# Optimization experiments

Measured on AMD Instinct MI355X. Metric: run time of the kernel, lower is better.

The kernel has to match this reference:

```python
import math
import jax
import jax.numpy as jnp
from jax import lax

D_MODEL = 1024
BATCH = 32
SEQ = 2048
DEPTH = 1
DEC_BATCH = 8
DEC_SEQ = 16
PAST_LEN = 4096

CHUNK = 64
Q_BLOCK = 128
DIFF_HEADS = 8
DIFF_HEAD_DIM = 64
DIFF_V_DIM = 2 * DIFF_HEAD_DIM
MLA_HEADS = 16
MLA_NOPE_DIM = 64
MLA_ROPE_DIM = 32
MLA_V_DIM = 64
MLA_Q_LORA = 256
MLA_KV_LORA = 256
D_FF = 4 * D_MODEL
NUM_BUCKETS = 32
MAX_DISTANCE = 128
ROPE_THETA = 10000.0
EPS = 1e-6
NEG_INF = -1e30

DIFF_QK_W = DIFF_HEADS * 2 * DIFF_HEAD_DIM
DIFF_V_W = DIFF_HEADS * DIFF_V_DIM
IN_COLS = 2 * DIFF_QK_W + DIFF_V_W + MLA_Q_LORA + MLA_KV_LORA + MLA_ROPE_DIM + 2 * D_MODEL


def _in_splits():
    sizes = (DIFF_QK_W, DIFF_QK_W, DIFF_V_W, MLA_Q_LORA, MLA_KV_LORA, MLA_ROPE_DIM, D_MODEL, D_MODEL)
    out, acc = [], 0
    for s in sizes[:-1]:
        acc += s
        out.append(acc)
    return tuple(out)


def _rmsnorm(x, g):
    xf = x.astype(jnp.float32)
    y = xf * lax.rsqrt(jnp.mean(xf * xf, axis=-1, keepdims=True) + EPS) * g.astype(jnp.float32)
    return y.astype(x.dtype)


def _rope(x, pos):
    r = x.shape[-1]
    half = r // 2
    inv = jnp.power(ROPE_THETA, -jnp.arange(half, dtype=jnp.float32) * 2.0 / r)
    ang = pos.astype(jnp.float32)[:, None] * inv[None, :]
    ang = ang.reshape((ang.shape[0],) + (1,) * (x.ndim - 3) + (half,))
    cos, sin = jnp.cos(ang), jnp.sin(ang)
    xf = x.astype(jnp.float32)
    x1, x2 = xf[..., :half], xf[..., half:]
    return jnp.concatenate([x1 * cos - x2 * sin, x2 * cos + x1 * sin], axis=-1).astype(x.dtype)


def _t5_bias(q_pos, k_pos, table):
    rel = k_pos[None, :] - q_pos[:, None]
    half = NUM_BUCKETS // 2
    max_exact = half // 2
    n = jnp.abs(rel)
    nf = jnp.maximum(n, max_exact).astype(jnp.float32)
    large = max_exact + (jnp.log(nf / max_exact) / math.log(MAX_DISTANCE / max_exact)
                         * (half - max_exact)).astype(jnp.int32)
    large = jnp.minimum(large, half - 1)
    bucket = jnp.where(rel > 0, half, 0) + jnp.where(n < max_exact, n, large)
    return jnp.transpose(table[bucket].astype(jnp.float32), (2, 0, 1))


def _chunk_mask(q_pos, k_pos):
    return (k_pos // CHUNK)[None, :] <= (q_pos // CHUNK)[:, None]


def _sweep_queries(fn, qs, q_pos):
    t = q_pos.shape[0]
    if t <= Q_BLOCK:
        return fn(*qs, q_pos)
    nb = t // Q_BLOCK

    def to_blocks(a):
        return jnp.moveaxis(a.reshape((a.shape[0], nb, Q_BLOCK) + a.shape[2:]), 1, 0)

    out = lax.map(lambda args: fn(*args[0], args[1]),
                  (tuple(to_blocks(a) for a in qs), q_pos.reshape(nb, Q_BLOCK)))
    out = jnp.moveaxis(out, 0, 1)
    return out.reshape((out.shape[0], t) + out.shape[3:])


def _diff_attention(q, k_all, v_all, q_pos, k_pos, rel_bias, lam, subln, lambda_init):
    b, kl = k_all.shape[0], k_all.shape[1]
    k = k_all.reshape(b, kl, DIFF_HEADS, 2, DIFF_HEAD_DIM)
    scale = DIFF_HEAD_DIM ** -0.5

    def block(qb, qp):
        s = jnp.einsum('bqhnd,bkhnd->bnhqk', qb, k).astype(jnp.float32) * scale
        s = s + _t5_bias(qp, k_pos, rel_bias)[None, None]
        s = jnp.where(_chunk_mask(qp, k_pos)[None, None, None], s, NEG_INF)
        p = jax.nn.softmax(s, axis=-1)
        a = (p[:, 0] - lam * p[:, 1]).astype(v_all.dtype)
        return jnp.einsum('bhqk,bkhe->bqhe', a, v_all)

    o = _sweep_queries(block, (q,), q_pos)
    return _rmsnorm(o, subln) * (1.0 - lambda_init)


def _mla_attention(q_lat, q_rope, ckv_all, kr_all, q_pos, k_pos):
    scale = (MLA_NOPE_DIM + MLA_ROPE_DIM) ** -0.5

    def block(ql, qr, qp):
        s = (jnp.einsum('bqhc,bkc->bhqk', ql, ckv_all)
             + jnp.einsum('bqhr,bkr->bhqk', qr, kr_all)).astype(jnp.float32) * scale
        s = jnp.where(_chunk_mask(qp, k_pos)[None, None], s, NEG_INF)
        p = jax.nn.softmax(s, axis=-1).astype(ckv_all.dtype)
        return jnp.einsum('bhqk,bkc->bqhc', p, ckv_all)

    return _sweep_queries(block, (q_lat, q_rope), q_pos)


def _layer(x, q_pos, k_pos, past, layer_idx, rel_bias, norm_mix, w_in, lam_q1, lam_k1, lam_q2, lam_k2,
           diff_subln, mla_q_norm, mla_w_uq, mla_kv_norm, mla_w_uk, mla_w_uv, w_o_diff, w_o_mla, w_out,
           norm_mlp, w_up, w_down):
    b, t, _ = x.shape
    h = _rmsnorm(x, norm_mix)
    z = jnp.einsum('btd,dc->btc', h, w_in)
    q_d, k_d, v_d, c_q, c_kv, k_r, g_d, g_m = jnp.split(z, _in_splits(), axis=-1)

    k_new = k_d.reshape(b, t, DIFF_HEADS, 2 * DIFF_HEAD_DIM)
    v_new = v_d.reshape(b, t, DIFF_HEADS, DIFF_V_DIM)
    ckv_new = _rmsnorm(c_kv, mla_kv_norm)
    kr_new = _rope(k_r, q_pos)
    if past is None:
        k_all, v_all, ckv_all, kr_all = k_new, v_new, ckv_new, kr_new
    else:
        k_all = jnp.concatenate([past[0], k_new], axis=1)
        v_all = jnp.concatenate([past[1], v_new], axis=1)
        ckv_all = jnp.concatenate([past[2], ckv_new], axis=1)
        kr_all = jnp.concatenate([past[3], kr_new], axis=1)

    lambda_init = 0.8 - 0.6 * math.exp(-0.3 * layer_idx)
    lam = (jnp.exp(jnp.sum(lam_q1.astype(jnp.float32) * lam_k1.astype(jnp.float32)))
           - jnp.exp(jnp.sum(lam_q2.astype(jnp.float32) * lam_k2.astype(jnp.float32))) + lambda_init)
    q = q_d.reshape(b, t, DIFF_HEADS, 2, DIFF_HEAD_DIM)
    diff_out = _diff_attention(q, k_all, v_all, q_pos, k_pos, rel_bias, lam, diff_subln, lambda_init)

    cq = _rmsnorm(c_q, mla_q_norm)
    qm = jnp.einsum('btc,chd->bthd', cq, mla_w_uq)
    q_nope, q_rope = qm[..., :MLA_NOPE_DIM], _rope(qm[..., MLA_NOPE_DIM:], q_pos)
    q_lat = jnp.einsum('bthd,chd->bthc', q_nope, mla_w_uk)
    o_lat = _mla_attention(q_lat, q_rope, ckv_all, kr_all, q_pos, k_pos)
    mla_out = jnp.einsum('bthc,chd->bthd', o_lat, mla_w_uv)

    o_d = jnp.einsum('bthe,hed->btd', diff_out, w_o_diff)
    o_m = jnp.einsum('bthe,hed->btd', mla_out, w_o_mla)
    merged = jax.nn.sigmoid(g_d) * o_d + jax.nn.sigmoid(g_m) * o_m
    x = x + jnp.einsum('btd,de->bte', merged, w_out)

    u = jax.nn.relu(jnp.einsum('btd,df->btf', _rmsnorm(x, norm_mlp), w_up))
    x = x + jnp.einsum('btf,fd->btd', u * u, w_down)
    return x, (k_new, v_new, ckv_new, kr_new)


def setup_inputs(seed: int = 0) -> dict:
    key = jax.random.key(seed)
    ks = jax.random.split(key, 32)

    def nrm(k, shape, scale):
        return jax.random.normal(k, shape, dtype=jnp.float32) * scale

    def gain(k, shape):
        return 1.0 + nrm(k, shape, 0.05)

    L = DEPTH
    return {
        'x_prompt': nrm(ks[0], (BATCH, SEQ, D_MODEL), 1.0),
        'x_sample': nrm(ks[1], (DEC_BATCH, DEC_SEQ, D_MODEL), 1.0),
        'cache_diff_k': nrm(ks[2], (L, DEC_BATCH, PAST_LEN, DIFF_HEADS, 2 * DIFF_HEAD_DIM), 1.0),
        'cache_diff_v': nrm(ks[3], (L, DEC_BATCH, PAST_LEN, DIFF_HEADS, DIFF_V_DIM), 1.0),
        'cache_mla_ckv': nrm(ks[4], (L, DEC_BATCH, PAST_LEN, MLA_KV_LORA), 1.0),
        'cache_mla_krope': nrm(ks[5], (L, DEC_BATCH, PAST_LEN, MLA_ROPE_DIM), 1.0),
        'rel_bias': nrm(ks[6], (NUM_BUCKETS, DIFF_HEADS), 0.5),
        'norm_mix': gain(ks[7], (L, D_MODEL)),
        'w_in': nrm(ks[8], (L, D_MODEL, IN_COLS), D_MODEL ** -0.5),
        'lam_q1': nrm(ks[9], (L, DIFF_HEAD_DIM), 0.1),
        'lam_k1': nrm(ks[10], (L, DIFF_HEAD_DIM), 0.1),
        'lam_q2': nrm(ks[11], (L, DIFF_HEAD_DIM), 0.1),
        'lam_k2': nrm(ks[12], (L, DIFF_HEAD_DIM), 0.1),
        'diff_subln': gain(ks[13], (L, DIFF_V_DIM)),
        'mla_q_norm': gain(ks[14], (L, MLA_Q_LORA)),
        'mla_w_uq': nrm(ks[15], (L, MLA_Q_LORA, MLA_HEADS, MLA_NOPE_DIM + MLA_ROPE_DIM), MLA_Q_LORA ** -0.5),
        'mla_kv_norm': gain(ks[16], (L, MLA_KV_LORA)),
        'mla_w_uk': nrm(ks[17], (L, MLA_KV_LORA, MLA_HEADS, MLA_NOPE_DIM), MLA_KV_LORA ** -0.5),
        'mla_w_uv': nrm(ks[18], (L, MLA_KV_LORA, MLA_HEADS, MLA_V_DIM), MLA_KV_LORA ** -0.5),
        'w_o_diff': nrm(ks[19], (L, DIFF_HEADS, DIFF_V_DIM, D_MODEL), DIFF_V_W ** -0.5),
        'w_o_mla': nrm(ks[20], (L, MLA_HEADS, MLA_V_DIM, D_MODEL), (MLA_HEADS * MLA_V_DIM) ** -0.5),
        'w_out': nrm(ks[21], (L, D_MODEL, D_MODEL), D_MODEL ** -0.5),
        'norm_mlp': gain(ks[22], (L, D_MODEL)),
        'w_up': nrm(ks[23], (L, D_MODEL, D_FF), D_MODEL ** -0.5),
        'w_down': nrm(ks[24], (L, D_FF, D_MODEL), D_FF ** -0.5),
        'norm_final': gain(ks[25], (D_MODEL,)),
    }


def reference(x_prompt, x_sample, cache_diff_k, cache_diff_v, cache_mla_ckv, cache_mla_krope, rel_bias,
              norm_mix, w_in, lam_q1, lam_k1, lam_q2, lam_k2, diff_subln, mla_q_norm, mla_w_uq, mla_kv_norm,
              mla_w_uk, mla_w_uv, w_o_diff, w_o_mla, w_out, norm_mlp, w_up, w_down, norm_final):
    past_len = cache_diff_k.shape[2]
    pos_p = jnp.arange(x_prompt.shape[1], dtype=jnp.int32)
    pos_s = past_len + jnp.arange(x_sample.shape[1], dtype=jnp.int32)
    kpos_s = jnp.arange(past_len + x_sample.shape[1], dtype=jnp.int32)

    xp, xs = x_prompt, x_sample
    rows_p, rows_s = [], []
    for l in range(DEPTH):
        lw = (norm_mix[l], w_in[l], lam_q1[l], lam_k1[l], lam_q2[l], lam_k2[l], diff_subln[l], mla_q_norm[l],
              mla_w_uq[l], mla_kv_norm[l], mla_w_uk[l], mla_w_uv[l], w_o_diff[l], w_o_mla[l], w_out[l],
              norm_mlp[l], w_up[l], w_down[l])
        xp, rp = _layer(xp, pos_p, pos_p, None, l, rel_bias, *lw)
        past = (cache_diff_k[l], cache_diff_v[l], cache_mla_ckv[l], cache_mla_krope[l])
        xs, rs = _layer(xs, pos_s, kpos_s, past, l, rel_bias, *lw)
        rows_p.append(rp)
        rows_s.append(rs)

    y_prompt = _rmsnorm(xp, norm_final)
    y_sample = _rmsnorm(xs, norm_final)
    new_diff_k_prompt = jnp.stack([r[0] for r in rows_p])
    new_diff_v_prompt = jnp.stack([r[1] for r in rows_p])
    new_mla_ckv_prompt = jnp.stack([r[2] for r in rows_p])
    new_mla_krope_prompt = jnp.stack([r[3] for r in rows_p])
    new_diff_k_sample = jnp.stack([r[0] for r in rows_s])
    new_diff_v_sample = jnp.stack([r[1] for r in rows_s])
    new_mla_ckv_sample = jnp.stack([r[2] for r in rows_s])
    new_mla_krope_sample = jnp.stack([r[3] for r in rows_s])
    return (y_prompt, y_sample, new_diff_k_prompt, new_diff_v_prompt, new_mla_ckv_prompt, new_mla_krope_prompt,
            new_diff_k_sample, new_diff_v_sample, new_mla_ckv_sample, new_mla_krope_sample)
```

## Files before the change

### kernel.hip

```cpp
#include <hip/hip_runtime.h>
#include <hip/hip_cooperative_groups.h>
#include <cstdio>
#include <cstdint>
namespace cg = cooperative_groups;
namespace pg8 {
#define PG8_LAS __attribute__((address_space(3)))
typedef unsigned short bf16_t;
typedef short bf16x8 __attribute__((ext_vector_type(8)));
typedef float f32x4 __attribute__((ext_vector_type(4)));
typedef unsigned u32x4 __attribute__((ext_vector_type(4)));
constexpr int BM = 256, BK = 64, HALF = 128, HTB = HALF * BK * 2  , STAGE_BYTES = 8 * HTB, NXCD = 8, WGM = 8;

__host__ __device__ __forceinline__ int lds_byte(int r, int c) { const int st = (r >> 4) * 2 + (c >> 5), rr = r & 15, cc = c & 31, ob = rr * 64 + cc * 2; return st * 1024 + (ob ^ (((ob >> 9) & 1) << 5)); }
__host__ __device__ __forceinline__ void stage_rc(int b, int& R, int& C) { const int st = b / 1024, sb = b % 1024, swz = sb ^ (((sb >> 9) & 1) << 5); R = (st >> 1) * 16 + swz / 64; C = (st & 1) * 32 + (swz % 64) / 2; }
__host__ __device__ __forceinline__ int perm32(int rho) { const int n = rho >> 4, i = rho & 15; return 8 * (i >> 2) + 4 * n + (i & 3); }

struct Unit { int pm, pn; };
struct Gemm { const bf16_t* A; const bf16_t* Bt; int M, N, K, ld; };

struct StaticOrder {
    int nM, nN, nwg, G, c;
    __host__ __device__ void init(int M, int N, int G_, int c_) { nM = M / BM; nN = N / BM; nwg = nM * nN; G = G_; c = c_; }
    __host__ __device__ bool next(int i, Unit& u) const {
        const long L = (long)i * G + c; if (L >= nwg) return false;
// ... 117 lines not shown
    if constexpr (Epi::AFTER_DRAIN) { E.fused(acc, cur, wr, wc, fr, fq, lds, wid, lane); S.done(cur); }
#undef PG8_SA
#undef PG8_SB
#undef PG8_STAGE
#undef PG8_LDA
#undef PG8_LDB
#undef PG8_MMA
#undef PG8_WAIT_V
#undef PG8_WAIT_L
#undef PG8_BAR
#undef PG8_SCHED
}
}

#define LAS __attribute__((address_space(3)))
typedef unsigned short bf16;
typedef float f32x4 __attribute__((ext_vector_type(4)));
typedef float f32x2 __attribute__((ext_vector_type(2)));
typedef float f32x16 __attribute__((ext_vector_type(16)));
typedef short bf16x8 __attribute__((ext_vector_type(8)));
typedef short s16x4 __attribute__((ext_vector_type(4)));
typedef unsigned u32x4 __attribute__((ext_vector_type(4)));
typedef unsigned u32x2 __attribute__((ext_vector_type(2)));

constexpr int DM = 1024, NB = 32, TS = 2048, SB = 8, ST = 16, PAST = 4096;
constexpr int NPG = 2;
constexpr int RG = NB * TS / NPG;
constexpr int GBATCH = NB / NPG;
constexpr int NGRP = NPG + 1;
constexpr int NIN = 5888;
constexpr float LOG2E = 1.4426950408889634f;
constexpr float EPSN = 1e-6f;
constexpr int NSPLIT = 4;
constexpr int CACHE_ROWS = SB * PAST;

constexpr size_t O_YP = 0, O_YS = 67108864, O_KDP = 67239936, O_VDP = 134348800, O_CKVP = 201457664, O_KRP = 218234880,
                 O_KDS = 220332032, O_VDS = 220463104, O_CKVS = 220594176, O_KRS = 220626944;
constexpr size_t MiB = 1u << 20;
constexpr size_t WS_TAB = 0;
constexpr size_t WS_ROPE = 8192;
constexpr size_t WS_WIN = 1 * MiB;
constexpr size_t WS_WUQ = WS_WIN + (size_t)NIN * 1024 * 2;
constexpr size_t WS_WUKV = WS_WUQ + 1536 * 256 * 2;
constexpr size_t WS_WOD = WS_WUKV + 2048 * 256 * 2;
constexpr size_t WS_WOM = WS_WOD + 2 * MiB;
constexpr size_t WS_WOUT = WS_WOM + 2 * MiB;
constexpr size_t WS_WUP = WS_WOUT + 2 * MiB;
constexpr size_t WS_WDN = WS_WUP + 8 * MiB;
constexpr size_t WS_WEND = WS_WDN + 8 * MiB;
constexpr size_t WS_SAMP = 37 * MiB;
constexpr size_t WS_PART = 44 * MiB;
constexpr size_t WS_PO_D = WS_PART, WS_PO_M = WS_PART + 8 * MiB, WS_PM = WS_PART + 12 * MiB, WS_PL = WS_PM + 131072;
constexpr size_t WS_PROMPT = 58 * MiB;
constexpr size_t GRP_BYTES_PER_ROW = 27720;
constexpr size_t WS_NEED = WS_PROMPT + (size_t)RG * GRP_BYTES_PER_ROW;
static_assert(WS_WEND <= WS_SAMP && WS_SAMP + 256 * GRP_BYTES_PER_ROW <= WS_PART && WS_PL + 131072 <= WS_PROMPT, "ws map");
constexpr size_t C_KDC = 0, C_VDC = 64 * MiB, C_KNC = 128 * MiB, C_VMC = 192 * MiB, C_CKVC = 256 * MiB, C_KRC = 272 * MiB;

struct Args { const float* in[26]; float* out; unsigned char* ws; int pad0, pad1; };

struct Grp {
    const float* x; float* y; float* okd; float* ovd; float* ockv; float* okr;
    int nvalid, ntiles, sample;
    bf16 *QD, *KD, *VD, *QN, *U, *XN, *QR, *KN, *VM, *GD, *GM, *DO, *MO, *CQ, *CKV, *KR; float* ZS; float* SSQ;
};
__device__ __forceinline__ Grp make_grp(const Args& a, int g) {
    Grp G; unsigned char* base; size_t RC;
    if (g == 0) {
        G.x = a.in[1]; G.y = a.out + O_YS; G.okd = a.out + O_KDS; G.ovd = a.out + O_VDS; G.ockv = a.out + O_CKVS; G.okr = a.out + O_KRS;
        G.nvalid = SB * ST; G.ntiles = 1; G.sample = 1; base = a.ws + WS_SAMP; RC = 256;
    } else {
        const size_t r0 = (size_t)(g - 1) * RG;
        G.x = a.in[0] + r0 * 1024; G.y = a.out + O_YP + r0 * 1024; G.okd = a.out + O_KDP + r0 * 1024; G.ovd = a.out + O_VDP + r0 * 1024;
        G.ockv = a.out + O_CKVP + r0 * 256; G.okr = a.out + O_KRP + r0 * 32;
        G.nvalid = RG; G.ntiles = RG / 256; G.sample = 0; base = a.ws + WS_PROMPT; RC = RG;
    }
    G.QD = (bf16*)(base); G.KD = (bf16*)(base + RC * 2048); G.VD = (bf16*)(base + RC * 4096); G.QN = (bf16*)(base + RC * 6144); G.U = (bf16*)base;
    G.XN = (bf16*)(base + RC * 8192); G.QR = (bf16*)(base + RC * 10240); G.KN = (bf16*)(base + RC * 11264); G.VM = (bf16*)(base + RC * 13312);
    G.GD = (bf16*)(base + RC * 15360); G.GM = (bf16*)(base + RC * 17408); G.DO = (bf16*)(base + RC * 19456); G.MO = (bf16*)(base + RC * 21504);
    G.ZS = (float*)(base + RC * 23552); G.CQ = (bf16*)(base + RC * 26624); G.CKV = (bf16*)(base + RC * 27136); G.KR = (bf16*)(base + RC * 27648); G.SSQ = (float*)(base + RC * 27712);
    return G;
}

template <int M> __device__ __forceinline__ float swz_xor(float v) { return __int_as_float(__builtin_amdgcn_ds_swizzle(__float_as_int(v), 0x1F | (M << 10))); }
__device__ __forceinline__ float half_sum32(float v) { v += swz_xor<1>(v); v += swz_xor<2>(v); v += swz_xor<4>(v); v += swz_xor<8>(v); v += swz_xor<16>(v); return v; }
__device__ __forceinline__ float wave_sum(float v) {
    v = half_sum32(v);
    auto rr = __builtin_amdgcn_permlane32_swap(__float_as_uint(v), __float_as_uint(v), false, false);
    return __uint_as_float(rr[0]) + __uint_as_float(rr[1]);
}
typedef __bf16 bf16x2_hw __attribute__((ext_vector_type(2)));
__device__ __forceinline__ unsigned pk2(float lo, float hi) { f32x2 v = {lo, hi}; bf16x2_hw b = __builtin_convertvector(v, bf16x2_hw); return __builtin_bit_cast(unsigned, b); }
__device__ __forceinline__ unsigned f2bf(float f) { return pk2(f, 0.f) & 0xffffu; }
__device__ __forceinline__ float bflo(unsigned w) { return __builtin_bit_cast(float, w << 16); }
__device__ __forceinline__ float bfhi(unsigned w) { return __builtin_bit_cast(float, w & 0xffff0000u); }
__device__ __forceinline__ void st_bf4(bf16* p, f32x4 v) { u32x2 w; w.x = pk2(v[0], v[1]); w.y = pk2(v[2], v[3]); *(u32x2*)p = w; }
__device__ __forceinline__ f32x4 ld_bf4(const bf16* p) { const u32x2 w = *(const u32x2*)p; return (f32x4){bflo(w.x), bfhi(w.x), bflo(w.y), bfhi(w.y)}; }
__device__ __forceinline__ float sigm(float x) { return 1.f / (1.f + __expf(-x)); }

#define EPI_LOOP(BODY) \
    _Pragma("unroll") for (int ai = 0; ai < 2; ++ai) _Pragma("unroll") for (int m = 0; m < 4; ++m) { const int row = u.pm * 256 + ai * 128 + wr * 64 + m * 16 + fr; const size_t rw = (size_t)row; (void)rw; \
    _Pragma("unroll") for (int bj = 0; bj < 2; ++bj) _Pragma("unroll") for (int n = 0; n < 2; ++n) { const int cl = bj * 128 + wc * 32 + n * 16 + 4 * fq; const f32x4 v = acc[ai][bj][m][n]; BODY } asm volatile("" ::: "memory"); }

#define EPI_LOOP_P(...) \
    _Pragma("unroll") for (int ai = 0; ai < 2; ++ai) _Pragma("unroll") for (int m = 0; m < 4; ++m) { const int row = u.pm * 256 + ai * 128 + wr * 64 + m * 16 + fr; const size_t rw = (size_t)row; (void)rw; \
    _Pragma("unroll") for (int bj = 0; bj < 2; ++bj) { const int cl = bj * 128 + wc * 32 + 8 * fq; const f32x4 v0 = acc[ai][bj][m][0], v1 = acc[ai][bj][m][1]; __VA_ARGS__ } asm volatile("" ::: "memory"); }
__device__ __forceinline__ void st_bf8(bf16* p, f32x4 a, f32x4 b) { u32x4 w; w.x = pk2(a[0], a[1]); w.y = pk2(a[2], a[3]); w.z = pk2(b[0], b[1]); w.w = pk2(b[2], b[3]); *(u32x4*)p = w; }
__device__ __forceinline__ void ld_bf8(const bf16* p, f32x4& a, f32x4& b) { const u32x4 w = *(const u32x4*)p; a = (f32x4){bflo(w.x), bfhi(w.x), bflo(w.y), bfhi(w.y)}; b = (f32x4){bflo(w.z), bfhi(w.z), bflo(w.w), bfhi(w.w)}; }
__device__ __forceinline__ f32x4 sigm4(f32x4 v) { return (f32x4){sigm(v[0]), sigm(v[1]), sigm(v[2]), sigm(v[3])}; }
typedef const f32x4 (&AccRef)[2][2][4][2];

struct EpiIn {
    static constexpr bool PERM = true, AFTER_DRAIN = false;
    bf16 *QD, *KD, *VD, *GD, *GM; float *ZS, *okd, *ovd; int nvalid; float qs;
    __device__ __forceinline__ void operator()(AccRef acc, const pg8::Unit& u, int wr, int wc, int fr, int fq) const {
        const int t = u.pn;
        if (t < 4) { const int c0 = t * 256; EPI_LOOP_P( st_bf8(QD + rw * 1024 + c0 + cl, v0 * qs, v1 * qs); ) }
        else if (t < 8) { const int c0 = (t - 4) * 256; EPI_LOOP_P( st_bf8(KD + rw * 1024 + c0 + cl, v0, v1); if (row < nvalid) { float* o = okd + rw * 1024 + c0 + cl; *(f32x4*)o = v0; *(f32x4*)(o + 4) = v1; } ) }
        else if (t < 12) { const int c0 = (t - 8) * 256; EPI_LOOP_P( st_bf8(VD + rw * 1024 + c0 + cl, v0, v1); if (row < nvalid) { float* o = ovd + rw * 1024 + c0 + cl; *(f32x4*)o = v0; *(f32x4*)(o + 4) = v1; } ) }
        else if (t < 15) { const int c0 = (t - 12) * 256; EPI_LOOP_P( float* o = ZS + rw * 768 + c0 + cl; *(f32x4*)o = v0; *(f32x4*)(o + 4) = v1; ) }
        else if (t < 19) { const int c0 = (t - 15) * 256; EPI_LOOP_P( st_bf8(GD + rw * 1024 + c0 + cl, sigm4(v0), sigm4(v1)); ) }
        else { const int c0 = (t - 19) * 256; EPI_LOOP_P( st_bf8(GM + rw * 1024 + c0 + cl, sigm4(v0), sigm4(v1)); ) }
    }
};
struct EpiQ {
    static constexpr bool PERM = false, AFTER_DRAIN = false;
    bf16 *QN, *QR; const float* rope; int sample; float qs;
    __device__ __forceinline__ void operator()(AccRef acc, const pg8::Unit& u, int wr, int wc, int fr, int fq) const {
        const int t = u.pn;
        if (t < 4) { const int c0 = t * 256; EPI_LOOP( st_bf4(QN + rw * 1024 + c0 + cl, v * qs); ) }
        else {
            const int c0 = (t - 4) * 256;
#pragma unroll
// ... 172 lines not shown
        ((u32x2*)(G.CKV + (size_t)r * 256))[lane] = (u32x2){pk2(o2[0], o2[1]), pk2(o2[2], o2[3])};
        if (r < G.nvalid) ((f32x4*)(G.ockv + (size_t)r * 256))[lane] = o2;
        if (lane < 16) {
            const int pos = G.sample ? (PAST + (r & (ST - 1))) : (r & (TS - 1));
            const float x1 = z[512 + lane], x2 = z[512 + 16 + lane];
            const f32x2 cs = *(const f32x2*)(rope + (size_t)pos * 32 + 2 * lane);
            const float a = x1 * cs[0] - x2 * cs[1], b = x2 * cs[0] + x1 * cs[1];
            G.KR[(size_t)r * 32 + lane] = (bf16)f2bf(a); G.KR[(size_t)r * 32 + 16 + lane] = (bf16)f2bf(b);
            if (r < G.nvalid) { G.okr[(size_t)r * 32 + lane] = a; G.okr[(size_t)r * 32 + 16 + lane] = b; }
        }
    }
}

__device__ __forceinline__ void tr_item(const float* W, int K, int N, bf16* WT, int k0, int n0, int drow0, LAS float* scr, int lane, const float* kgain = nullptr) {
#pragma unroll 8
    for (int i = 0; i < 32; ++i) { const int kk = 2 * i + (lane >> 5); const float gk = kgain ? kgain[k0 + kk] : 1.f; scr[kk * 33 + (lane & 31)] = W[(size_t)(k0 + kk) * N + n0 + (lane & 31)] * gk; }
    asm volatile("s_waitcnt lgkmcnt(0)" ::: "memory");
    const int c = lane & 7;
#pragma unroll
    for (int j = 0; j < 4; ++j) { const int n = (lane >> 3) + 8 * j; const LAS float* s = scr + (8 * c) * 33 + n;
        u32x4 o; o.x = pk2(s[0 * 33], s[1 * 33]); o.y = pk2(s[2 * 33], s[3 * 33]); o.z = pk2(s[4 * 33], s[5 * 33]); o.w = pk2(s[6 * 33], s[7 * 33]);
        *(u32x4*)(WT + (size_t)(drow0 + n) * K + k0 + 8 * c) = o; }
    asm volatile("s_waitcnt lgkmcnt(0)" ::: "memory");
}
__device__ __forceinline__ int map_in(int n0) {
    if (n0 < 3616) return n0;
    if (n0 < 4640) return n0 - 3616 + 3840;
    return n0 - 4640 + 4864;
}
__device__ __forceinline__ int map_uq(int n0) { const int hh = n0 / 96, d0 = n0 % 96; return d0 < 64 ? hh * 64 + d0 : 1024 + hh * 32 + (d0 - 64); }
__device__ __forceinline__ void cvt8(const float* src, bf16* dst, size_t n8, size_t gt, size_t ngt) {
    for (size_t i = gt; i < n8; i += ngt) { const f32x4 a = ((const f32x4*)src)[2 * i], b = ((const f32x4*)src)[2 * i + 1];
        ((u32x4*)dst)[i] = (u32x4){pk2(a[0], a[1]), pk2(a[2], a[3]), pk2(b[0], b[1]), pk2(b[2], b[3])}; }
}
__device__ __forceinline__ void phase_prologue(const Args& a, LAS unsigned char* lds, int gw, int ngw, int lane, int wave) {
    unsigned char* ws = a.ws;
    LAS float* scr = (LAS float*)(lds + wave * 16384);
    constexpr int I_IN = 16 * 177, I_UQ = 4 * 48, I_UK = 4 * 32, I_UV = 4 * 32, I_O = 16 * 32, I_UP = 16 * 128, I_DN = 64 * 32;
    constexpr int NITEMS = I_IN + I_UQ + I_UK + I_UV + 3 * I_O + I_UP + I_DN;
    for (int it = gw; it < NITEMS; it += ngw) {
        int r = it;
        if (r < I_IN) { const int kb = r / 177, nb = r % 177; tr_item(a.in[8], 1024, 5664, (bf16*)(ws + WS_WIN), 64 * kb, 32 * nb, map_in(32 * nb), scr, lane); continue; } r -= I_IN;
        if (r < I_UQ) { const int kb = r / 48, nb = r % 48; tr_item(a.in[15], 256, 1536, (bf16*)(ws + WS_WUQ), 64 * kb, 32 * nb, map_uq(32 * nb), scr, lane); continue; } r -= I_UQ;
        if (r < I_UK) { const int kb = r / 32, nb = r % 32; tr_item(a.in[17], 256, 1024, (bf16*)(ws + WS_WUKV), 64 * kb, 32 * nb, 32 * nb, scr, lane); continue; } r -= I_UK;
        if (r < I_UV) { const int kb = r / 32, nb = r % 32; tr_item(a.in[18], 256, 1024, (bf16*)(ws + WS_WUKV), 64 * kb, 32 * nb, 1024 + 32 * nb, scr, lane); continue; } r -= I_UV;
        if (r < I_O) { const int kb = r / 32, nb = r % 32; tr_item(a.in[19], 1024, 1024, (bf16*)(ws + WS_WOD), 64 * kb, 32 * nb, 32 * nb, scr, lane); continue; } r -= I_O;
        if (r < I_O) { const int kb = r / 32, nb = r % 32; tr_item(a.in[20], 1024, 1024, (bf16*)(ws + WS_WOM), 64 * kb, 32 * nb, 32 * nb, scr, lane); continue; } r -= I_O;
        if (r < I_O) { const int kb = r / 32, nb = r % 32; tr_item(a.in[21], 1024, 1024, (bf16*)(ws + WS_WOUT), 64 * kb, 32 * nb, 32 * nb, scr, lane); continue; } r -= I_O;
        if (r < I_UP) { const int kb = r / 128, nb = r % 128; tr_item(a.in[23], 1024, 4096, (bf16*)(ws + WS_WUP), 64 * kb, 32 * nb, 32 * nb, scr, lane, a.in[22]); continue; } r -= I_UP;
        { const int kb = r / 32, nb = r % 32; tr_item(a.in[24], 4096, 1024, (bf16*)(ws + WS_WDN), 64 * kb, 32 * nb, 32 * nb, scr, lane); }
    }
    const size_t gt = (size_t)gw * 64 + lane, ngt = (size_t)ngw * 64;
    { u32x4* z = (u32x4*)(ws + WS_WIN + (size_t)3616 * 2048); for (size_t i = gt; i < (size_t)224 * 128; i += ngt) z[i] = (u32x4){0u, 0u, 0u, 0u}; }
    unsigned char* cb = ws + WS_PROMPT;
    cvt8(a.in[2], (bf16*)(cb + C_KDC), (size_t)CACHE_ROWS * 128, gt, ngt);
    cvt8(a.in[3], (bf16*)(cb + C_VDC), (size_t)CACHE_ROWS * 128, gt, ngt);
    cvt8(a.in[4], (bf16*)(cb + C_CKVC), (size_t)CACHE_ROWS * 32, gt, ngt);
    cvt8(a.in[5], (bf16*)(cb + C_KRC), (size_t)CACHE_ROWS * 4, gt, ngt);
    float* tab = (float*)(ws + WS_TAB);
    for (size_t i = gt; i < 8 * 192; i += ngt) {
        const int h = (int)i / 192, idx = (int)i % 192, rel = idx - 128, n = rel < 0 ? -rel : rel;
        int bucket = n;
        if (n >= 8) { int j = (31 - __clz(n * n)) - 6; bucket = 8 + j; if (bucket > 15) bucket = 15; }
        if (rel > 0) bucket += 16;
        tab[i] = (a.in[6][bucket * 8 + h] - a.in[6][15 * 8 + h]) * LOG2E;
    }
    if (gt == 0) {
        float d1 = 0.f, d2 = 0.f;
        for (int i = 0; i < 64; ++i) { d1 += a.in[9][i] * a.in[10][i]; d2 += a.in[11][i] * a.in[12][i]; }
        tab[1536] = expf(d1) - expf(d2) + 0.2f;
    }
    float* rope = (float*)(ws + WS_ROPE);
    for (size_t i = gt; i < (size_t)(PAST + ST) * 16; i += ngt) {
        const int pos = (int)(i >> 4), k = (int)(i & 15);
        const float inv = __builtin_amdgcn_exp2f(-(float)k * 0.8304820237218406f);
        const float ang = (float)pos * inv;
        const double rev = (double)ang * 0.15915494309189535;
        const float fr = (float)(rev - __builtin_rint(rev));
        rope[2 * i] = __builtin_amdgcn_cosf(fr); rope[2 * i + 1] = __builtin_amdgcn_sinf(fr);
    }
}

#ifndef ATTMASK
#define ATTMASK 15
#endif
constexpr int AL_TAB = 0, AL_WSF = 6144, AL_TILE = 8192;

__device__ __forceinline__ int crow(int r, int hi) { return (r & 3) + 8 * (r >> 2) + 4 * hi; }
__device__ __forceinline__ float xmax32(float v) { auto rr = __builtin_amdgcn_permlane32_swap(__float_as_uint(v), __float_as_uint(v), false, false); return fmaxf(__uint_as_float(rr[0]), __uint_as_float(rr[1])); }
__device__ __forceinline__ float xsum32(float v) { auto rr = __builtin_amdgcn_permlane32_swap(__float_as_uint(v), __float_as_uint(v), false, false); return __uint_as_float(rr[0]) + __uint_as_float(rr[1]); }
typedef __bf16 bf16x2_t __attribute__((ext_vector_type(2)));
__device__ __forceinline__ unsigned cvtpk(float lo, float hi) { f32x2 v = {lo, hi}; bf16x2_t b = __builtin_convertvector(v, bf16x2_t); return __builtin_bit_cast(unsigned, b); }
__device__ __forceinline__ bf16x8 pack8(float a0, float a1, float a2, float a3, float a4, float a5, float a6, float a7) {
    u32x4 w = {cvtpk(a0, a1), cvtpk(a2, a3), cvtpk(a4, a5), cvtpk(a6, a7)}; return __builtin_bit_cast(bf16x8, w);
}
typedef short v4i16_t __attribute__((ext_vector_type(4)));
__device__ __forceinline__ s16x4 vtr(const LAS unsigned char* p) { return __builtin_bit_cast(s16x4, __builtin_amdgcn_ds_read_tr16_b64_v4i16((LAS v4i16_t*)p)); }

template <int DQK, int DV> struct AttnState { bf16x8 qf[DQK / 16]; f32x16 o[DV / 32]; f32x16 negm; float m, l; };
constexpr float ATT_THR = 8.0f;

template <int DQK, int DV, bool HAS_BIAS>
__device__ __forceinline__ void attn_tile(AttnState<DQK, DV>& st, const LAS unsigned char* Kt, const LAS unsigned char* Vt, int bias_mode, const LAS float* tab, int rel0, int nkeys, bool first, LAS float* wsf, int lane) {
    constexpr int PK = DQK * 2 + 16, PV = DV * 2 + 64, KS = DQK / 16, NDB = DV / 32;
    const int q = lane & 31, hi = lane >> 5;
    f32x16 p0, p1;
    const LAS unsigned char* kp = Kt + q * PK + hi * 16;
// ... 259 lines not shown
            }
            const float ss = wave_sum(val[0] * val[0] + val[1] * val[1]);
            const float rs = 0.8f / sqrtf(ss * (1.f / 128.f) + EPSN);
            bf16* o = G.DO + (size_t)(b * ST + qq) * 1024 + h * 128;
            o[lane] = (bf16)f2bf(val[0] * rs * subln[lane]); o[lane + 64] = (bf16)f2bf(val[1] * rs * subln[lane + 64]);
        } else {
            const int i2 = it - SB * 8 * ST; const int qq = i2 & 15, h = (i2 >> 4) & 15, b = i2 >> 8;
            const int wu0 = 512 + (b * 16 + h) * NSPLIT;
            float M = -1e30f;
#pragma unroll
            for (int s = 0; s < NSPLIT; ++s) M = fmaxf(M, PM[(wu0 + s) * 32 + qq]);
            float L = 0.f, a0 = 0.f;
#pragma unroll
            for (int s = 0; s < NSPLIT; ++s) { const float w = __builtin_amdgcn_exp2f(PM[(wu0 + s) * 32 + qq] - M); L += PL[(wu0 + s) * 32 + qq] * w;
                a0 += POm[((size_t)(wu0 - 512 + s) * 32 + qq) * 64 + lane] * w; }
            G.MO[(size_t)(b * ST + qq) * 1024 + h * 64 + lane] = (bf16)f2bf(a0 / L);
        }
    }
}

__device__ __forceinline__ void diffmix_block(const Grp& G, int b, int h, int qb, float lam, const float* subln, int tid) {
    const int lane = tid & 63, wid = tid >> 6;
    const float g0 = subln[2 * lane] * 0.8f, g1 = subln[2 * lane + 1] * 0.8f;
    const size_t row0 = (size_t)b * TS + qb * 256 + wid * 32;
#pragma unroll 1
    for (int rb = 0; rb < 32; rb += 16) {
        unsigned a[16], c[16];
#pragma unroll
        for (int r = 0; r < 16; ++r) { a[r] = *((const unsigned*)(G.DO + (row0 + rb + r) * 1024 + h * 128) + lane); c[r] = *((const unsigned*)(G.XN + (row0 + rb + r) * 1024 + h * 128) + lane); }
#pragma unroll
        for (int r = 0; r < 16; ++r) {
            const float v0 = bflo(a[r]) - lam * bflo(c[r]), v1 = bfhi(a[r]) - lam * bfhi(c[r]);
            const float ss = wave_sum(v0 * v0 + v1 * v1);
            const float rs = 1.0f / sqrtf(ss * (1.f / 128.f) + EPSN);
            *((unsigned*)(G.DO + (row0 + rb + r) * 1024 + h * 128) + lane) = pk2(v0 * rs * g0, v1 * rs * g1);
        }
    }
}

__device__ __forceinline__ void phase_attention(const Args& a, const Grp& G, LAS unsigned char* lds, const int tid_in) {
    int tid_ = tid_in; asm volatile("" : "+v"(tid_));
    const int tid = tid_, lane = tid & 63, wid = __builtin_amdgcn_readfirstlane(tid >> 6);
    const float* tabg = (const float*)(a.ws + WS_TAB);
    for (int i = tid; i < 8 * 192; i += 512) ((LAS float*)(lds + AL_TAB))[i] = tabg[i];
    const float lam = tabg[1536];
    const float* subln = a.in[13];
    __syncthreads();
    if (G.sample) {
        if (wid < 4) {
            constexpr int TBD = 64 * (64 * 2 + 16) + 64 * (128 * 2 + 64);
            LAS unsigned char* wt = lds + AL_TILE + wid * TBD;
            LAS float* wsf = (LAS float*)(lds + AL_WSF) + wid * 64;
            const LAS float* tab0 = (const LAS float*)(lds + AL_TAB);
            const unsigned char* cb = a.ws + WS_PROMPT;
            for (int wu = (int)blockIdx.x * 4 + wid; wu < 1024; wu += (int)gridDim.x * 4) {
                const int s = wu & 3; const int j0 = s == 0 ? 0 : 17 + 16 * (s - 1), j1 = 17 + 16 * s;
                if (wu < 512) {
#if ATTMASK & 1
 const int n = (wu >> 2) & 1, h = (wu >> 3) & 7, b = wu >> 6;
                    attn_unit_wave<true>(G, cb, b, h, n, j0, j1, wu, (float*)(a.ws + WS_PO_D), (float*)(a.ws + WS_PM), (float*)(a.ws + WS_PL), wt, wsf, tab0, tid);
#endif
                } else {
#if ATTMASK & 2
 const int i2 = wu - 512; const int h = (i2 >> 2) & 15, b = i2 >> 6;
                    attn_unit_wave<false>(G, cb, b, h, 0, j0, j1, wu, (float*)(a.ws + WS_PO_M) - (size_t)512 * 32 * 64, (float*)(a.ws + WS_PM), (float*)(a.ws + WS_PL), wt, wsf, tab0, tid);
#endif
                }
            }
        }
    } else {
        const int Gn = (int)gridDim.x, bx = (int)blockIdx.x;
        const int vcu = (Gn % 8 == 0) ? (bx % 8) * (Gn / 8) + bx / 8 : bx;
        for (int v = vcu; v < 256; v += Gn) {
            const int p = v & 3;
#if ATTMASK & 4
            for (int r = 0; r < GBATCH * 8 / 64; ++r) { const int bh = r * 64 + (v >> 2), b = bh >> 3, h = bh & 7;
                for (int n = 0; n < 2; ++n)
                    for (int i = 0; i < 2; ++i) attn_unit_coop<true>(G, b, h, i ? p : 7 - p, n, lds, tid_in);
                asm volatile("s_waitcnt vmcnt(0)" ::: "memory"); __syncthreads();
                int t2 = tid_in; asm volatile("" : "+v"(t2));
                diffmix_block(G, b, h, 7 - p, lam, subln, t2); diffmix_block(G, b, h, p, lam, subln, t2); }
#endif
#if ATTMASK & 8
            for (int r = 0; r < GBATCH * 16 / 64; ++r) { const int bh = r * 64 + (v >> 2), b = bh >> 4, h = bh & 15;
                for (int i = 0; i < 2; ++i) attn_unit_coop<false>(G, b, h, i ? p : 7 - p, 0, lds, tid_in); }
#endif
        }
    }
}

constexpr int LDS_BYTES = 147456;
#ifndef PHMASK
#define PHMASK 0xffff
#endif

#define XB_TMO      128
#define XB_XCNT(j)  (256  + 64 * (j))
#define XB_XSUB(j)  (1280 + 64 * (j))
#define XB_XGEN(j)  (2304 + 64 * (j))
#define XB_TOP      3328
#define XB_TOPGEN   3392
#define XCD_BAR_WORDS 3456
#define XB_SPIN_CAP (1u << 18)

__device__ __forceinline__ unsigned xb_ld(unsigned* p)              { return __hip_atomic_load(p, __ATOMIC_RELAXED, __HIP_MEMORY_SCOPE_AGENT); }
__device__ __forceinline__ unsigned xb_add(unsigned* p, unsigned v) { return __hip_atomic_fetch_add(p, v, __ATOMIC_RELAXED, __HIP_MEMORY_SCOPE_AGENT); }
__device__ __forceinline__ unsigned xb_xcc_id() { return (unsigned)__builtin_amdgcn_s_getreg((3 << 11) | 20) & 0xFu; }
// ... 46 lines not shown
            asm volatile("s_waitcnt vmcnt(0)" ::: "memory");
        } else {
            XB_SPIN(xb_ld(&bar[XB_XGEN(b.x)]) == gen, bar);
            __builtin_amdgcn_fence(__ATOMIC_ACQUIRE, "agent");
            asm volatile("s_waitcnt vmcnt(0)" ::: "memory");
        }
    }
    __syncthreads();
}

constexpr size_t WS_BAR = 786432;
constexpr int LDS_BARST = 131072 + 512;
constexpr int LDS_PTAB = 131072;
__device__ __forceinline__ const void* lds_ptr(LAS const unsigned long long* pt, int i) {
    const unsigned long long v = pt[i];
    const unsigned lo = __builtin_amdgcn_readfirstlane((unsigned)v), hi = __builtin_amdgcn_readfirstlane((unsigned)(v >> 32));
    return (const void*)(const __attribute__((address_space(1))) void*)(((unsigned long long)hi << 32) | lo);
}
__device__ __forceinline__ Args load_args(LAS unsigned char* lds) {
    int z = 0; asm volatile("" : "+s"(z));
    LAS const unsigned long long* pt = (LAS const unsigned long long*)(lds + LDS_PTAB + z);
    Args a;
#pragma unroll
    for (int i = 0; i < 26; ++i) a.in[i] = (const float*)lds_ptr(pt, i);
    a.out = (float*)lds_ptr(pt, 26); a.ws = (unsigned char*)lds_ptr(pt, 27); a.pad0 = 0; a.pad1 = 0;
    return a;
}
#define GBAR() do { int z_ = 0; asm volatile("" : "+s"(z_)); XcdBarrier b_; b_.bar = (unsigned*)((unsigned char*)lds_ptr((LAS const unsigned long long*)(lds + LDS_PTAB + z_), 27) + WS_BAR); \
    b_.x = xb_xcc_id(); b_.st = (volatile LAS unsigned*)(lds + LDS_BARST + z_); xcd_barrier(b_, s_wave == 0 && __builtin_amdgcn_mbcnt_hi(~0u, __builtin_amdgcn_mbcnt_lo(~0u, (unsigned)z_)) == 0u); } while (0)
#define PH_BEGIN int w_ = s_wave, g_ = g; asm volatile("" : "+s"(w_), "+s"(g_)); int zz_ = 0; asm volatile("" : "+s"(zz_)); int lane_ = (int)__builtin_amdgcn_mbcnt_hi(~0u, __builtin_amdgcn_mbcnt_lo(~0u, (unsigned)zz_)); asm volatile("" : "+v"(lane_)); const int lane = lane_, wave = w_, tid_ = w_ * 64 + lane; (void)tid_; \
    const int gw = (int)blockIdx.x * 8 + wave, ngw = (int)gridDim.x * 8; const Args a = load_args(lds); unsigned char* ws = a.ws; const float* rope = (const float*)(ws + WS_ROPE); (void)rope; const Grp G = make_grp(a, g_); const int M = G.ntiles * 256; (void)lane; (void)gw; (void)ngw; (void)M;
__global__ void __launch_bounds__(512, 2) fwd_megakernel(Args ka) {
    extern __shared__ __attribute__((aligned(16))) unsigned char lds_raw[];
    LAS unsigned char* lds = (LAS unsigned char*)lds_raw;
    cg::grid_group grid = cg::this_grid();
    if (threadIdx.x == 0) {
        LAS unsigned long long* pt = (LAS unsigned long long*)(lds + LDS_PTAB);
#pragma unroll
        for (int i = 0; i < 26; ++i) pt[i] = (unsigned long long)ka.in[i];
        pt[26] = (unsigned long long)ka.out; pt[27] = (unsigned long long)ka.ws;
    }
    if (threadIdx.x == 0) { ((LAS unsigned*)(lds + LDS_BARST))[0] = 0u; ((LAS unsigned*)(lds + LDS_BARST))[1] = 0u; }
    __syncthreads();
    const int s_wave = __builtin_amdgcn_readfirstlane((int)threadIdx.x >> 6);
    (void)xcd_barrier_post((unsigned*)(ka.ws + WS_BAR), (volatile LAS unsigned*)(lds + LDS_BARST));
#if PHMASK & 1
    { const int tid = threadIdx.x, lane = tid & 63, wave = __builtin_amdgcn_readfirstlane(tid >> 6); const Args a = load_args(lds);
      phase_prologue(a, lds, (int)blockIdx.x * 8 + wave, (int)gridDim.x * 8, lane, wave); }
#endif
    if (ka.pad0 == 0x5a17) grid.sync();
    { const int g = 0; (void)g; GBAR(); }

#pragma unroll 1
    for (int g = 0; g < NGRP; ++g) {
        { PH_BEGIN rms_rows_bf16(G.x, G.XN, a.in[7], G.nvalid, M, gw, ngw, lane, G.SSQ); }
        GBAR();
#if PHMASK & 2
        { PH_BEGIN EpiIn E{G.QD, G.KD, G.VD, G.GD, G.GM, G.ZS, G.okd, G.ovd, G.nvalid, 0.125f * LOG2E};
          run_gemm(lds, G.XN, (const bf16*)(ws + WS_WIN), M, NIN, 1024, E, tid_); }
#endif
        GBAR();
        { PH_BEGIN phase_small(G, a.in[14], a.in[16], rope, gw, ngw, lane); }
        GBAR();
#if PHMASK & 4
        { PH_BEGIN EpiQ E{G.QN, G.QR, rope, G.sample, 0.10206207261596575f * LOG2E};
          run_gemm(lds, G.CQ, (const bf16*)(ws + WS_WUQ), M, 1536, 256, E, tid_); }
#endif
#if PHMASK & 8
        { PH_BEGIN EpiKV E{G.KN, G.VM};
          run_gemm(lds, G.CKV, (const bf16*)(ws + WS_WUKV), M, 2048, 256, E, tid_); }
        if (g == 0) { PH_BEGIN EpiKV E{(bf16*)(ws + WS_PROMPT + C_KNC), (bf16*)(ws + WS_PROMPT + C_VMC)};
          run_gemm(lds, (const bf16*)(ws + WS_PROMPT + C_CKVC), (const bf16*)(ws + WS_WUKV), CACHE_ROWS, 2048, 256, E, tid_); }
#endif
        GBAR();
#if PHMASK & 16
        { PH_BEGIN phase_attention(a, G, lds, tid_); }
#endif
        GBAR();
        if (g == 0) {
            { PH_BEGIN phase_combine(G, (const float*)(ws + WS_PO_D), (const float*)(ws + WS_PO_M), (const float*)(ws + WS_PM), (const float*)(ws + WS_PL), ((const float*)(ws + WS_TAB))[1536], a.in[13], gw, ngw, lane); }
            GBAR();
        }
#if PHMASK & 32
        { PH_BEGIN EpiM1 E{G.GD, G.XN}; run_gemm(lds, G.DO, (const bf16*)(ws + WS_WOD), M, 1024, 1024, E, tid_); }
        { PH_BEGIN EpiM2 E{G.GM, G.XN}; run_gemm(lds, G.MO, (const bf16*)(ws + WS_WOM), M, 1024, 1024, E, tid_); }
#endif
        GBAR();
#if PHMASK & 64
        { PH_BEGIN EpiOut E{G.x, G.GD, G.SSQ, G.nvalid}; run_gemm(lds, G.XN, (const bf16*)(ws + WS_WOUT), M, 1024, 1024, E, tid_); }
#endif
        GBAR();
#if PHMASK & 128
        { PH_BEGIN EpiUp E{G.U, G.SSQ}; run_gemm(lds, G.GD, (const bf16*)(ws + WS_WUP), M, 4096, 1024, E, tid_);
          if (g == 0) { for (int i = tid_ + (int)blockIdx.x * 512; i < G.nvalid * 1024; i += (int)gridDim.x * 512) G.y[i] = bflo((unsigned)G.GD[i]); } }
#endif
        GBAR();
#if PHMASK & 256
        if (g == 0) {
#pragma unroll 1
            for (int sk = 0; sk < 8; ++sk) { PH_BEGIN int s_ = sk; asm volatile("" : "+s"(s_)); EpiDownAtomic E{G.y, G.nvalid};
                run_gemm(lds, G.U + s_ * 512, (const bf16*)(ws + WS_WDN) + s_ * 512, M, 1024, 512, E, tid_, 4096, 4 * s_); }
        } else
        { PH_BEGIN EpiDown E{G.GD, G.y, G.nvalid}; run_gemm(lds, G.U, (const bf16*)(ws + WS_WDN), M, 1024, 4096, E, tid_); }
#endif
        GBAR();
        { PH_BEGIN rms_rows_f32_inplace(G.y, a.in[25], G.nvalid, gw, ngw, lane); }
    }
}

extern "C" void kernel_launch(void* const* d_in, const int* in_sizes, int n_in, void* d_out, int out_size, void* d_ws, size_t ws_size, hipStream_t stream) {
    static int grid = 0;
    if (grid == 0) {
        if (n_in != 26 || ws_size < WS_NEED) { fprintf(stderr, "kernel_launch: need 26 inputs and %zu bytes of workspace; got %d, %zu\n", (size_t)WS_NEED, n_in, ws_size); grid = -1; return; }
        int dev = 0, cus = 0, per_cu = 0;
        if (hipGetDevice(&dev) != hipSuccess || hipDeviceGetAttribute(&cus, hipDeviceAttributeMultiprocessorCount, dev) != hipSuccess) { grid = -1; return; }
        if (hipFuncSetAttribute((const void*)fwd_megakernel, hipFuncAttributeMaxDynamicSharedMemorySize, LDS_BYTES) != hipSuccess) { fprintf(stderr, "kernel_launch: hipFuncSetAttribute failed\n"); grid = -1; return; }
        if (hipOccupancyMaxActiveBlocksPerMultiprocessor(&per_cu, (const void*)fwd_megakernel, 512, LDS_BYTES) != hipSuccess || per_cu < 1) { fprintf(stderr, "kernel_launch: occupancy query says %d\n", per_cu); per_cu = 1; }
        (void)hipGetLastError();
        grid = cus;
    }
    if (grid < 0) return;
    if (hipMemsetAsync((char*)d_ws + WS_BAR, 0, 16384, stream) != hipSuccess) { fprintf(stderr, "kernel_launch: memset failed\n"); return; }
    Args a{};
    for (int i = 0; i < 26; ++i) a.in[i] = (const float*)d_in[i];
    a.out = (float*)d_out; a.ws = (unsigned char*)d_ws;
    void* args[] = {&a};
    hipError_t e = hipLaunchCooperativeKernel((const void*)fwd_megakernel, dim3(grid), dim3(512), args, LDS_BYTES, stream);
    if (e != hipSuccess) fprintf(stderr, "kernel_launch: cooperative launch failed: %s (grid %d)\n", hipGetErrorString(e), grid);
}
```

Before: 4.614 ms.

## Interleave sample and prompt group phases into shared grid-barrier steps

Replaces the sequential per-group phase loop with a 19-step schedule. Each step can run phases from the sample group and the two prompt groups back to back before a single grid barrier, so the small sample-group phases share barriers with prompt work instead of paying for their own. The per-group workspace layout is compacted by aliasing buffers with disjoint lifetimes (MO reuses QN, ZS reuses KN, CQ reuses DO). The converted cache moves to a separate region so the prompt-group scratch does not overwrite it. This risks read/write hazards between phases that now share a barrier step, and the workspace requirement grows.

```diff
diff --git a/kernel.hip b/kernel.hip
--- a/kernel.hip
+++ b/kernel.hip
@@ -193,8 +193,9 @@
 constexpr size_t WS_PART = 44 * MiB;
 constexpr size_t WS_PO_D = WS_PART, WS_PO_M = WS_PART + 8 * MiB, WS_PM = WS_PART + 12 * MiB, WS_PL = WS_PM + 131072;
 constexpr size_t WS_PROMPT = 58 * MiB;
-constexpr size_t GRP_BYTES_PER_ROW = 27720;
-constexpr size_t WS_NEED = WS_PROMPT + (size_t)RG * GRP_BYTES_PER_ROW;
+constexpr size_t GRP_BYTES_PER_ROW = 21632;
+constexpr size_t WS_CACHE = WS_PROMPT + (size_t)RG * GRP_BYTES_PER_ROW;
+constexpr size_t WS_NEED = WS_CACHE + 274 * MiB;
 static_assert(WS_WEND <= WS_SAMP && WS_SAMP + 256 * GRP_BYTES_PER_ROW <= WS_PART && WS_PL + 131072 <= WS_PROMPT, "ws map");
 constexpr size_t C_KDC = 0, C_VDC = 64 * MiB, C_KNC = 128 * MiB, C_VMC = 192 * MiB, C_CKVC = 256 * MiB, C_KRC = 272 * MiB;
 
@@ -216,10 +217,10 @@
         G.ockv = a.out + O_CKVP + r0 * 256; G.okr = a.out + O_KRP + r0 * 32;
         G.nvalid = RG; G.ntiles = RG / 256; G.sample = 0; base = a.ws + WS_PROMPT; RC = RG;
     }
-    G.QD = (bf16*)(base); G.KD = (bf16*)(base + RC * 2048); G.VD = (bf16*)(base + RC * 4096); G.QN = (bf16*)(base + RC * 6144); G.U = (bf16*)base;
-    G.XN = (bf16*)(base + RC * 8192); G.QR = (bf16*)(base + RC * 10240); G.KN = (bf16*)(base + RC * 11264); G.VM = (bf16*)(base + RC * 13312);
-    G.GD = (bf16*)(base + RC * 15360); G.GM = (bf16*)(base + RC * 17408); G.DO = (bf16*)(base + RC * 19456); G.MO = (bf16*)(base + RC * 21504);
-    G.ZS = (float*)(base + RC * 23552); G.CQ = (bf16*)(base + RC * 26624); G.CKV = (bf16*)(base + RC * 27136); G.KR = (bf16*)(base + RC * 27648); G.SSQ = (float*)(base + RC * 27712);
+    G.QD = (bf16*)(base); G.KD = (bf16*)(base + RC * 2048); G.VD = (bf16*)(base + RC * 4096); G.QN = (bf16*)(base + RC * 6144); G.U = (bf16*)base; G.MO = G.QN;
+    G.XN = (bf16*)(base + RC * 8192); G.KN = (bf16*)(base + RC * 10240); G.VM = (bf16*)(base + RC * 12288); G.ZS = (float*)(base + RC * 10240);
+    G.GD = (bf16*)(base + RC * 14336); G.GM = (bf16*)(base + RC * 16384); G.DO = (bf16*)(base + RC * 18432); G.CQ = (bf16*)(base + RC * 18432); G.CKV = (bf16*)(base + RC * 18944);
+    G.QR = (bf16*)(base + RC * 20480); G.KR = (bf16*)(base + RC * 21504); G.SSQ = (float*)(base + RC * 21568);
     return G;
 }
 
@@ -498,7 +499,7 @@
     }
     const size_t gt = (size_t)gw * 64 + lane, ngt = (size_t)ngw * 64;
     { u32x4* z = (u32x4*)(ws + WS_WIN + (size_t)3616 * 2048); for (size_t i = gt; i < (size_t)224 * 128; i += ngt) z[i] = (u32x4){0u, 0u, 0u, 0u}; }
-    unsigned char* cb = ws + WS_PROMPT;
+    unsigned char* cb = ws + WS_CACHE;
     cvt8(a.in[2], (bf16*)(cb + C_KDC), (size_t)CACHE_ROWS * 128, gt, ngt);
     cvt8(a.in[3], (bf16*)(cb + C_VDC), (size_t)CACHE_ROWS * 128, gt, ngt);
     cvt8(a.in[4], (bf16*)(cb + C_CKVC), (size_t)CACHE_ROWS * 32, gt, ngt);
@@ -864,7 +865,7 @@
             LAS unsigned char* wt = lds + AL_TILE + wid * TBD;
             LAS float* wsf = (LAS float*)(lds + AL_WSF) + wid * 64;
             const LAS float* tab0 = (const LAS float*)(lds + AL_TAB);
-            const unsigned char* cb = a.ws + WS_PROMPT;
+            const unsigned char* cb = a.ws + WS_CACHE;
             for (int wu = (int)blockIdx.x * 4 + wid; wu < 1024; wu += (int)gridDim.x * 4) {
                 const int s = wu & 3; const int j0 = s == 0 ? 0 : 17 + 16 * (s - 1), j1 = 17 + 16 * s;
                 if (wu < 512) {
@@ -1017,59 +1018,42 @@
     { const int g = 0; (void)g; GBAR(); }
 
 #pragma unroll 1
-    for (int g = 0; g < NGRP; ++g) {
-        { PH_BEGIN rms_rows_bf16(G.x, G.XN, a.in[7], G.nvalid, M, gw, ngw, lane, G.SSQ); }
-        GBAR();
-#if PHMASK & 2
-        { PH_BEGIN EpiIn E{G.QD, G.KD, G.VD, G.GD, G.GM, G.ZS, G.okd, G.ovd, G.nvalid, 0.125f * LOG2E};
-          run_gemm(lds, G.XN, (const bf16*)(ws + WS_WIN), M, NIN, 1024, E, tid_); }
-#endif
-        GBAR();
-        { PH_BEGIN phase_small(G, a.in[14], a.in[16], rope, gw, ngw, lane); }
-        GBAR();
-#if PHMASK & 4
-        { PH_BEGIN EpiQ E{G.QN, G.QR, rope, G.sample, 0.10206207261596575f * LOG2E};
-          run_gemm(lds, G.CQ, (const bf16*)(ws + WS_WUQ), M, 1536, 256, E, tid_); }
-#endif
-#if PHMASK & 8
-        { PH_BEGIN EpiKV E{G.KN, G.VM};
-          run_gemm(lds, G.CKV, (const bf16*)(ws + WS_WUKV), M, 2048, 256, E, tid_); }
-        if (g == 0) { PH_BEGIN EpiKV E{(bf16*)(ws + WS_PROMPT + C_KNC), (bf16*)(ws + WS_PROMPT + C_VMC)};
-          run_gemm(lds, (const bf16*)(ws + WS_PROMPT + C_CKVC), (const bf16*)(ws + WS_WUKV), CACHE_ROWS, 2048, 256, E, tid_); }
-#endif
-        GBAR();
-#if PHMASK & 16
-        { PH_BEGIN phase_attention(a, G, lds, tid_); }
-#endif
-        GBAR();
-        if (g == 0) {
-            { PH_BEGIN phase_combine(G, (const float*)(ws + WS_PO_D), (const float*)(ws + WS_PO_M), (const float*)(ws + WS_PM), (const float*)(ws + WS_PL), ((const float*)(ws + WS_TAB))[1536], a.in[13], gw, ngw, lane); }
-            GBAR();
-        }
-#if PHMASK & 32
-        { PH_BEGIN EpiM1 E{G.GD, G.XN}; run_gemm(lds, G.DO, (const bf16*)(ws + WS_WOD), M, 1024, 1024, E, tid_); }
-        { PH_BEGIN EpiM2 E{G.GM, G.XN}; run_gemm(lds, G.MO, (const bf16*)(ws + WS_WOM), M, 1024, 1024, E, tid_); }
-#endif
-        GBAR();
-#if PHMASK & 64
-        { PH_BEGIN EpiOut E{G.x, G.GD, G.SSQ, G.nvalid}; run_gemm(lds, G.XN, (const bf16*)(ws + WS_WOUT), M, 1024, 1024, E, tid_); }
-#endif
-        GBAR();
-#if PHMASK & 128
-        { PH_BEGIN EpiUp E{G.U, G.SSQ}; run_gemm(lds, G.GD, (const bf16*)(ws + WS_WUP), M, 4096, 1024, E, tid_);
-          if (g == 0) { for (int i = tid_ + (int)blockIdx.x * 512; i < G.nvalid * 1024; i += (int)gridDim.x * 512) G.y[i] = bflo((unsigned)G.GD[i]); } }
-#endif
-        GBAR();
-#if PHMASK & 256
-        if (g == 0) {
+    for (int step = 0; step < 19; ++step) {
 #pragma unroll 1
-            for (int sk = 0; sk < 8; ++sk) { PH_BEGIN int s_ = sk; asm volatile("" : "+s"(s_)); EpiDownAtomic E{G.y, G.nvalid};
-                run_gemm(lds, G.U + s_ * 512, (const bf16*)(ws + WS_WDN) + s_ * 512, M, 1024, 512, E, tid_, 4096, 4 * s_); }
-        } else
-        { PH_BEGIN EpiDown E{G.GD, G.y, G.nvalid}; run_gemm(lds, G.U, (const bf16*)(ws + WS_WDN), M, 1024, 4096, E, tid_); }
-#endif
-        GBAR();
-        { PH_BEGIN rms_rows_f32_inplace(G.y, a.in[25], G.nvalid, gw, ngw, lane); }
+        for (int w = 0; w < 3; ++w) {
+            int ph = -1, g = 0;
+            if (w == 0) { if (step <= 9) { ph = step; g = 1; } else if (step <= 17) { ph = step - 9; g = 2; } else { ph = 9; g = 2; } }
+            else if (w == 1) { if (step == 9) { ph = 0; g = 2; } }
+            else { if (step <= 4) ph = step; else if (step == 5) ph = 10; else if (step <= 10) ph = step - 1; g = 0; }
+            ph = __builtin_amdgcn_readfirstlane(ph); g = __builtin_amdgcn_readfirstlane(g);
+            if (ph < 0) continue;
+            switch (ph) {
+            case 0: { PH_BEGIN rms_rows_bf16(G.x, G.XN, a.in[7], G.nvalid, M, gw, ngw, lane, G.SSQ); } break;
+            case 1: { PH_BEGIN EpiIn E{G.QD, G.KD, G.VD, G.GD, G.GM, G.ZS, G.okd, G.ovd, G.nvalid, 0.125f * LOG2E};
+                      run_gemm(lds, G.XN, (const bf16*)(ws + WS_WIN), M, NIN, 1024, E, tid_, 0, g == 0 ? 128 : 0); } break;
+            case 2: { PH_BEGIN phase_small(G, a.in[14], a.in[16], rope, gw, ngw, lane); } break;
+            case 3: { { PH_BEGIN EpiQ E{G.QN, G.QR, rope, G.sample, 0.10206207261596575f * LOG2E};
+                        run_gemm(lds, G.CQ, (const bf16*)(ws + WS_WUQ), M, 1536, 256, E, tid_); }
+                      { PH_BEGIN EpiKV E{G.KN, G.VM};
+                        run_gemm(lds, G.CKV, (const bf16*)(ws + WS_WUKV), M, 2048, 256, E, tid_); }
+                      if (g == 0) { PH_BEGIN EpiKV E{(bf16*)(ws + WS_CACHE + C_KNC), (bf16*)(ws + WS_CACHE + C_VMC)};
+                        run_gemm(lds, (const bf16*)(ws + WS_CACHE + C_CKVC), (const bf16*)(ws + WS_WUKV), CACHE_ROWS, 2048, 256, E, tid_); } } break;
+            case 4: { PH_BEGIN phase_attention(a, G, lds, tid_); } break;
+            case 5: { { PH_BEGIN EpiM1 E{G.GD, G.XN}; run_gemm(lds, G.DO, (const bf16*)(ws + WS_WOD), M, 1024, 1024, E, tid_); }
+                      { PH_BEGIN EpiM2 E{G.GM, G.XN}; run_gemm(lds, G.MO, (const bf16*)(ws + WS_WOM), M, 1024, 1024, E, tid_); } } break;
+            case 6: { PH_BEGIN EpiOut E{G.x, G.GD, G.SSQ, G.nvalid}; run_gemm(lds, G.XN, (const bf16*)(ws + WS_WOUT), M, 1024, 1024, E, tid_); } break;
+            case 7: { PH_BEGIN EpiUp E{G.U, G.SSQ}; run_gemm(lds, G.GD, (const bf16*)(ws + WS_WUP), M, 4096, 1024, E, tid_);
+                      if (g == 0) { for (int i = tid_ + (int)blockIdx.x * 512; i < G.nvalid * 1024; i += (int)gridDim.x * 512) G.y[i] = bflo((unsigned)G.GD[i]); } } break;
+            case 8: if (g == 0) {
+#pragma unroll 1
+                        for (int sk = 0; sk < 8; ++sk) { PH_BEGIN int s_ = sk; asm volatile("" : "+s"(s_)); EpiDownAtomic E{G.y, G.nvalid};
+                            run_gemm(lds, G.U + s_ * 512, (const bf16*)(ws + WS_WDN) + s_ * 512, M, 1024, 512, E, tid_, 4096, 4 * s_); }
+                    } else { PH_BEGIN EpiDown E{G.GD, G.y, G.nvalid}; run_gemm(lds, G.U, (const bf16*)(ws + WS_WDN), M, 1024, 4096, E, tid_); } break;
+            case 9: { PH_BEGIN rms_rows_f32_inplace(G.y, a.in[25], G.nvalid, gw, ngw, lane); } break;
+            default: { PH_BEGIN phase_combine(G, (const float*)(ws + WS_PO_D), (const float*)(ws + WS_PO_M), (const float*)(ws + WS_PM), (const float*)(ws + WS_PL), ((const float*)(ws + WS_TAB))[1536], a.in[13], gw, ngw, lane); } break;
+            }
+        }
+        if (step < 18) { const int g = 0; (void)g; GBAR(); }
     }
 }
 
```

New measurement: 4.552 ms, median of 2. Within noise of the previous version (-1.3%).
